# Performance work log

Measured on AMD Instinct MI355X. Metric: run time of the kernel, lower is better.

Reference implementation:

```python
import math
import jax, jax.numpy as jnp
from jax import lax
import numpy as np

D_MODEL = 1024
BATCH = 4
SEQ = 4096
DEPTH = 2

GRID_W = 64
CTX_LEN = 256
HEAD_DIM = 64
ROPE_FREQS = HEAD_DIM // 4
ROPE_THETA = 10000.0
Q_BLOCK = 128
EPS = 1e-6
ATTN_SCALE = HEAD_DIM ** -0.5

FOURIER_GROUP_DIM = 64
FOURIER_GROUPS = (3 * D_MODEL // 8) // FOURIER_GROUP_DIM
FOURIER_WIDTH = FOURIER_GROUPS * FOURIER_GROUP_DIM
DIFF_HEADS = D_MODEL // 256
DIFF_QK_WIDTH = DIFF_HEADS * 2 * HEAD_DIM
DIFF_V_DIM = 2 * HEAD_DIM
DIFF_V_WIDTH = DIFF_HEADS * DIFF_V_DIM
GQA_Q_HEADS = D_MODEL // 128
GQA_GROUP = 4
GQA_KV_HEADS = GQA_Q_HEADS // GQA_GROUP
GQA_Q_WIDTH = GQA_Q_HEADS * HEAD_DIM
GQA_KV_WIDTH = GQA_KV_HEADS * HEAD_DIM
CONV_WIDTH = 3 * D_MODEL // 8
CONV_KERNEL = 31
N_BRANCHES = 4
D_FF = 4 * D_MODEL
N_MOD = 6

KV_SIZES = (DIFF_QK_WIDTH, DIFF_V_WIDTH, GQA_KV_WIDTH, GQA_KV_WIDTH)
REST_SIZES = (FOURIER_WIDTH, DIFF_QK_WIDTH, GQA_Q_WIDTH, 2 * CONV_WIDTH, N_BRANCHES * D_MODEL)
KV_COLS = sum(KV_SIZES)
IN_COLS = KV_COLS + sum(REST_SIZES)


def _split(t, sizes):
    idx = np.cumsum(sizes)[:-1].tolist()
    return jnp.split(t, idx, axis=-1)


def _rms_norm(x, g):
    xf = x.astype(jnp.float32)
    y = xf * lax.rsqrt(jnp.mean(xf * xf, axis=-1, keepdims=True) + EPS)
    return (y * g.astype(jnp.float32)).astype(x.dtype)


def _layer_norm(x, g, b):
    xf = x.astype(jnp.float32)
    mu = jnp.mean(xf, axis=-1, keepdims=True)
    var = jnp.mean(jnp.square(xf - mu), axis=-1, keepdims=True)
    y = (xf - mu) * lax.rsqrt(var + EPS) * g.astype(jnp.float32) + b.astype(jnp.float32)
    return y.astype(x.dtype)


def _modulate(x, g, shift, scale):
    return _rms_norm(x, g) * (1 + scale) + shift


def _axial_rope_tables(seq_len):
    rows = seq_len // GRID_W
    row = jnp.repeat(jnp.arange(rows, dtype=jnp.float32), GRID_W)
    col = jnp.tile(jnp.arange(GRID_W, dtype=jnp.float32), rows)
    inv_freq = ROPE_THETA ** (-jnp.arange(ROPE_FREQS, dtype=jnp.float32) / ROPE_FREQS)
    ang = jnp.stack([row[:, None] * inv_freq, col[:, None] * inv_freq], axis=1)
    return jnp.cos(ang), jnp.sin(ang)


def _apply_rope(x, cos, sin):
    xf = x.astype(jnp.float32).reshape(x.shape[:-1] + (2, 2, ROPE_FREQS))
    bshape = (cos.shape[0],) + (1,) * (x.ndim - 3) + cos.shape[1:]
    cs, sn = cos.reshape(bshape), sin.reshape(bshape)
    re, im = xf[..., 0, :], xf[..., 1, :]
    out = jnp.stack([re * cs - im * sn, im * cs + re * sn], axis=-2)
    return out.reshape(x.shape).astype(x.dtype)


def _kv_heads(kv, k_norm):
    b, l = kv.shape[:2]
    dk, dv, gk, gv = _split(kv, KV_SIZES)
    dk = dk.reshape(b, l, DIFF_HEADS, 2, HEAD_DIM)
    dv = dv.reshape(b, l, DIFF_HEADS, DIFF_V_DIM)
    gk = _rms_norm(gk.reshape(b, l, GQA_KV_HEADS, HEAD_DIM), k_norm)
    gv = gv.reshape(b, l, GQA_KV_HEADS, HEAD_DIM)
    return dk, dv, gk, gv


def _diff_attention(dq, dk, dv, lam):
    s = jnp.einsum('bqhjd,bkhjd->bhjqk', dq, dk).astype(jnp.float32) * ATTN_SCALE
    p = jax.nn.softmax(s, axis=-1)
    a = (p[:, :, 0] - lam * p[:, :, 1]).astype(dv.dtype)
    return jnp.einsum('bhqk,bkhe->bqhe', a, dv)


def _gqa_attention(gq, gk, gv):
    s = jnp.einsum('bqhgd,bkhd->bhgqk', gq, gk).astype(jnp.float32) * ATTN_SCALE
    p = jax.nn.softmax(s, axis=-1).astype(gv.dtype)
    return jnp.einsum('bhgqk,bkhd->bqhgd', p, gv)


def _sweep_query_blocks(fn, qs):
    b, l = qs[0].shape[:2]
    n = l // Q_BLOCK
    def to_blocks(q):
        return jnp.moveaxis(q.reshape((b, n, Q_BLOCK) + q.shape[2:]), 1, 0)
    out = lax.map(lambda qb: fn(*qb), tuple(to_blocks(q) for q in qs))
    def from_blocks(o):
        return jnp.moveaxis(o, 0, 1).reshape((b, l) + o.shape[3:])
    return jax.tree_util.tree_map(from_blocks, out)


def _fourier_mix(u):
    b, l = u.shape[:2]
    ug = u.astype(jnp.float32).reshape(b, l, FOURIER_GROUPS, FOURIER_GROUP_DIM)
    y = jnp.fft.fft2(ug, axes=(1, 3), norm='ortho').real
    return y.reshape(b, l, FOURIER_WIDTH).astype(u.dtype)


def _conformer_conv(u, dw, dw_bias, ln_g, ln_b):
    a, g = jnp.split(u, 2, axis=-1)
    v = a * jax.nn.sigmoid(g)
    y = lax.conv_general_dilated(
        v, dw[:, None, :], window_strides=(1,),
        padding=[(CONV_KERNEL // 2, CONV_KERNEL // 2)],
        dimension_numbers=('NWC', 'WIO', 'NWC'),
        feature_group_count=CONV_WIDTH) + dw_bias
    return jax.nn.silu(_layer_norm(y, ln_g, ln_b))


def _token_mixer(h, kv_ctx, rope, lp, lam, lam_init):
    b, l = h.shape[:2]
    w_in = lp['w_in']
    if rope is None:
        rest = h @ w_in[:, KV_COLS:]
        dk, dv, gk, gv = kv_ctx
    else:
        proj = h @ w_in
        dk, dv, gk, gv = _kv_heads(proj[..., :KV_COLS], lp['k_norm'])
        rest = proj[..., KV_COLS:]
    u_f, dq, gq, u_c, gate_logits = _split(rest, REST_SIZES)
    dq = dq.reshape(b, l, DIFF_HEADS, 2, HEAD_DIM)
    gq = _rms_norm(gq.reshape(b, l, GQA_KV_HEADS, GQA_GROUP, HEAD_DIM), lp['q_norm'])
    if rope is None:
        o_d = _diff_attention(dq, dk, dv, lam)
        o_g = _gqa_attention(gq, gk, gv)
    else:
        cos, sin = rope
        dq, dk = _apply_rope(dq, cos, sin), _apply_rope(dk, cos, sin)
        gq, gk = _apply_rope(gq, cos, sin), _apply_rope(gk, cos, sin)
        cdk, cdv, cgk, cgv = kv_ctx
        dk_all = jnp.concatenate([dk, cdk], axis=1)
        dv_all = jnp.concatenate([dv, cdv], axis=1)
        gk_all = jnp.concatenate([gk, cgk], axis=1)
        gv_all = jnp.concatenate([gv, cgv], axis=1)
        o_d, o_g = _sweep_query_blocks(
            lambda qd, qg: (_diff_attention(qd, dk_all, dv_all, lam), _gqa_attention(qg, gk_all, gv_all)),
            (dq, gq))
    o_d = (_rms_norm(o_d, lp['subln']) * (1.0 - lam_init)).reshape(b, l, DIFF_V_WIDTH)
    o_g = o_g.reshape(b, l, GQA_Q_WIDTH)
    y_f = _fourier_mix(u_f)
    y_c = _conformer_conv(u_c, lp['conv_dw'], lp['conv_dw_bias'], lp['conv_ln_g'], lp['conv_ln_b'])
    g_f, g_d, g_g, g_c = jnp.split(jax.nn.sigmoid(gate_logits), N_BRANCHES, axis=-1)
    merged = (g_f * (y_f @ lp['w_br_fourier']) + g_d * (o_d @ lp['w_br_diff'])
              + g_g * (o_g @ lp['w_br_gqa']) + g_c * (y_c @ lp['w_br_conv']))
    return merged @ lp['w_out']


def _sq_relu_mlp(h, w1, w2):
    return jnp.square(jax.nn.relu(h @ w1)) @ w2


def setup_inputs(seed: int = 0) -> dict:
    key = jax.random.key(seed)
    ks = jax.random.split(key, 32)
    f32 = jnp.float32
    def nrm(k, shape, scale):
        return jax.random.normal(k, shape, f32) * scale
    def gain(k, shape):
        return 1.0 + 0.02 * jax.random.normal(k, shape, f32)
    D = D_MODEL
    return {
        "x": nrm(ks[0], (BATCH, SEQ, D), 1.0),
        "c": nrm(ks[1], (BATCH, D), 1.0),
        "ctx": nrm(ks[2], (BATCH, CTX_LEN, D), 1.0),
        "c_ctx": nrm(ks[3], (D,), 1.0),
        "w_mod": nrm(ks[4], (DEPTH, D, N_MOD * D), 0.5 * D ** -0.5),
        "b_mod": nrm(ks[5], (DEPTH, N_MOD * D), 0.01),
        "g_pre_mix": gain(ks[6], (DEPTH, D)),
        "g_post_mix": gain(ks[7], (DEPTH, D)),
        "g_pre_mlp": gain(ks[8], (DEPTH, D)),
        "g_post_mlp": gain(ks[9], (DEPTH, D)),
        "w_in": nrm(ks[10], (DEPTH, D, IN_COLS), D ** -0.5),
        "q_norm": gain(ks[11], (DEPTH, HEAD_DIM)),
        "k_norm": gain(ks[12], (DEPTH, HEAD_DIM)),
        "diff_lambda": nrm(ks[13], (DEPTH, 4, HEAD_DIM), 0.1),
        "diff_subln": gain(ks[14], (DEPTH, DIFF_V_DIM)),
        "conv_dw": nrm(ks[15], (DEPTH, CONV_KERNEL, CONV_WIDTH), CONV_KERNEL ** -0.5),
        "conv_dw_bias": nrm(ks[16], (DEPTH, CONV_WIDTH), 0.01),
        "conv_ln_g": gain(ks[17], (DEPTH, CONV_WIDTH)),
        "conv_ln_b": nrm(ks[18], (DEPTH, CONV_WIDTH), 0.01),
        "w_br_fourier": nrm(ks[19], (DEPTH, FOURIER_WIDTH, D), FOURIER_WIDTH ** -0.5),
        "w_br_diff": nrm(ks[20], (DEPTH, DIFF_V_WIDTH, D), DIFF_V_WIDTH ** -0.5),
        "w_br_gqa": nrm(ks[21], (DEPTH, GQA_Q_WIDTH, D), GQA_Q_WIDTH ** -0.5),
        "w_br_conv": nrm(ks[22], (DEPTH, CONV_WIDTH, D), CONV_WIDTH ** -0.5),
        "w_out": nrm(ks[23], (DEPTH, D, D), D ** -0.5),
        "w_ff1": nrm(ks[24], (DEPTH, D, D_FF), D ** -0.5),
        "w_ff2": nrm(ks[25], (DEPTH, D_FF, D), D_FF ** -0.5),
    }


def reference(x, c, ctx, c_ctx, w_mod, b_mod, g_pre_mix, g_post_mix, g_pre_mlp, g_post_mlp,
              w_in, q_norm, k_norm, diff_lambda, diff_subln, conv_dw, conv_dw_bias, conv_ln_g, conv_ln_b,
              w_br_fourier, w_br_diff, w_br_gqa, w_br_conv, w_out, w_ff1, w_ff2):
    rope = _axial_rope_tables(x.shape[1])
    xc = ctx
    for l in range(DEPTH):
        lp = {
            'w_in': w_in[l], 'q_norm': q_norm[l], 'k_norm': k_norm[l], 'subln': diff_subln[l],
            'conv_dw': conv_dw[l], 'conv_dw_bias': conv_dw_bias[l],
            'conv_ln_g': conv_ln_g[l], 'conv_ln_b': conv_ln_b[l],
            'w_br_fourier': w_br_fourier[l], 'w_br_diff': w_br_diff[l],
            'w_br_gqa': w_br_gqa[l], 'w_br_conv': w_br_conv[l], 'w_out': w_out[l],
        }
        lam_init = 0.8 - 0.6 * math.exp(-0.3 * l)
        lv = diff_lambda[l].astype(jnp.float32)
        lam = jnp.exp(jnp.sum(lv[0] * lv[1])) - jnp.exp(jnp.sum(lv[2] * lv[3])) + lam_init

        mod_x = (jax.nn.silu(c) @ w_mod[l] + b_mod[l])[:, None, :]
        mod_c = (jax.nn.silu(c_ctx) @ w_mod[l] + b_mod[l])[None, None, :]
        sx1, cx1, gx1, sx2, cx2, gx2 = jnp.split(mod_x, N_MOD, axis=-1)
        sc1, cc1, gc1, sc2, cc2, gc2 = jnp.split(mod_c, N_MOD, axis=-1)

        hc = _modulate(xc, g_pre_mix[l], sc1, cc1)
        kv_ctx = _kv_heads(hc @ w_in[l][:, :KV_COLS], k_norm[l])

        h = _modulate(x, g_pre_mix[l], sx1, cx1)
        x = x + gx1 * _rms_norm(_token_mixer(h, kv_ctx, rope, lp, lam, lam_init), g_post_mix[l])
        hm = _modulate(x, g_pre_mlp[l], sx2, cx2)
        x = x + gx2 * _rms_norm(_sq_relu_mlp(hm, w_ff1[l], w_ff2[l]), g_post_mlp[l])

        if l < DEPTH - 1:
            xc = xc + gc1 * _rms_norm(_token_mixer(hc, kv_ctx, None, lp, lam, lam_init), g_post_mix[l])
            hcm = _modulate(xc, g_pre_mlp[l], sc2, cc2)
            xc = xc + gc2 * _rms_norm(_sq_relu_mlp(hcm, w_ff1[l], w_ff2[l]), g_post_mlp[l])
    return x
```

## Files before the change

kernel.hip:

```cpp
#include <hip/hip_runtime.h>
#include <hip/hip_cooperative_groups.h>
#include <cstdint>
#include <cstdio>
namespace cg = cooperative_groups;

#define LAS __attribute__((address_space(3)))
#define DI __device__ __forceinline__
typedef unsigned short bf16_t;
typedef short bf16x8 __attribute__((ext_vector_type(8)));
typedef short s16x4 __attribute__((ext_vector_type(4)));
typedef float f32x4 __attribute__((ext_vector_type(4)));
typedef float f32x2 __attribute__((ext_vector_type(2)));
typedef float f32x16 __attribute__((ext_vector_type(16)));
typedef unsigned u32x4 __attribute__((ext_vector_type(4)));
typedef unsigned u32x2 __attribute__((ext_vector_type(2)));
typedef __bf16 bf16x2_t __attribute__((ext_vector_type(2)));

DI unsigned pk2(float lo, float hi) { f32x2 v = {lo, hi}; return __builtin_bit_cast(unsigned, __builtin_convertvector(v, bf16x2_t)); }
DI float bflo(unsigned u) { return __uint_as_float(u << 16); }
DI float bfhi(unsigned u) { return __uint_as_float(u & 0xffff0000u); }
DI float sigmoidf_(float x) { return __builtin_amdgcn_rcpf(1.0f + __builtin_amdgcn_exp2f(-1.44269504f * x)); }
DI int tid_() { int t = threadIdx.x; asm volatile("" : "+v"(t)); return t; }
DI float wave_sum(float v) {
#pragma unroll
// ... 545 lines not shown
DI void row_mod_store(const f32x4 (&x)[4], float rstd, const float* gain, const float* shift, const float* scale, bf16_t* hrow, int lane) {
#pragma unroll
    for (int i = 0; i < 4; ++i) { const int c = lane * 4 + 256 * i;
        const f32x4 g = *(const f32x4*)(gain + c), sh = *(const f32x4*)(shift + c), sc = *(const f32x4*)(scale + c);
        float o[4];
#pragma unroll
        for (int j = 0; j < 4; ++j) o[j] = x[i][j] * rstd * g[j] * (1.f + sc[j]) + sh[j];
        *(u32x2*)(hrow + c) = (u32x2){pk2(o[0], o[1]), pk2(o[2], o[3])}; }
}
DI float row_rstd(const f32x4 (&x)[4]) {
    float s = 0.f;
#pragma unroll
    for (int i = 0; i < 4; ++i) s += x[i][0] * x[i][0] + x[i][1] * x[i][1] + x[i][2] * x[i][2] + x[i][3] * x[i][3];
    s = wave_sum(s);
    return __builtin_amdgcn_rsqf(s * (1.0f / 1024.0f) + EPS);
}
DI void rows_first(const Ptrs& P) {
    const int tid = tid_(); const int lane = tid & 63, wv = tid >> 6;
    const float* MOD = (const float*)(P.ws + OFF_MOD);
    for (int row = blockIdx.x * 8 + wv; row < MTOT; row += gridDim.x * 8) {
        const float* xr = row < MLAT ? P.in[I_X] + (size_t)row * D : P.in[I_CTX] + (size_t)(row - MLAT) * D;
        const int mr = row < MLAT ? (row >> 12) : 4;
        f32x4 x[4];
#pragma unroll
        for (int i = 0; i < 4; ++i) x[i] = *(const f32x4*)(xr + lane * 4 + 256 * i);
        const float rstd = row_rstd(x);
        const float* mod = MOD + (size_t)mr * 6144;
        row_mod_store(x, rstd, P.in[I_GPREMIX], mod, mod + 1024, (bf16_t*)(P.ws + OFF_HS) + (size_t)row * D, lane);
    }
}
DI void rows_update(const Ptrs& P, int l, int which  , int nrows) {
    const int tid = tid_(); const int lane = tid & 63, wv = tid >> 6;
    const float* MOD = (const float*)(P.ws + OFF_MOD);
    const bf16_t* Y = (const bf16_t*)(P.ws + A_MIXO);
    const float* gpost = P.in[which ? I_GPOSTMLP : I_GPOSTMIX] + l * D;
    const bool do_h = (which == 0) || (l == 0);
    const int ln = which ? l + 1 : l;
    const float* gnext = which ? P.in[I_GPREMIX] + (do_h ? ln : 0) * D : P.in[I_GPREMLP] + l * D;
    for (int row = blockIdx.x * 8 + wv; row < nrows; row += gridDim.x * 8) {
        const bool lat = row < MLAT;
        const float* xin = lat ? ((l == 0 && which == 0) ? P.in[I_X] + (size_t)row * D : P.out + (size_t)row * D)
                               : ((which == 0) ? P.in[I_CTX] + (size_t)(row - MLAT) * D : (const float*)(P.ws + A_XC) + (size_t)(row - MLAT) * D);
        float* xout = lat ? P.out + (size_t)row * D : (float*)(P.ws + A_XC) + (size_t)(row - MLAT) * D;
        const int mr = lat ? (row >> 12) : 4;
        const float* mod = MOD + ((size_t)l * 5 + mr) * 6144;
        const float* gate = mod + (which ? 5 : 2) * 1024;
        f32x4 x[4], y[4];
#pragma unroll
        for (int i = 0; i < 4; ++i) { x[i] = *(const f32x4*)(xin + lane * 4 + 256 * i);
            const u32x2 yb = *(const u32x2*)(Y + (size_t)row * D + lane * 4 + 256 * i); y[i] = (f32x4){bflo(yb[0]), bfhi(yb[0]), bflo(yb[1]), bfhi(yb[1])}; }
        const float ry = row_rstd(y);
#pragma unroll
        for (int i = 0; i < 4; ++i) { const int c = lane * 4 + 256 * i; const f32x4 gp = *(const f32x4*)(gpost + c), gt = *(const f32x4*)(gate + c);
#pragma unroll
            for (int j = 0; j < 4; ++j) x[i][j] += gt[j] * (y[i][j] * ry * gp[j]);
            *(f32x4*)(xout + c) = x[i]; }
        if (do_h) {
            const float rx = row_rstd(x);
            const float* modn = MOD + ((size_t)ln * 5 + mr) * 6144;
            const float* shiftn = which ? modn : modn + 3 * 1024; const float* scalen = which ? modn + 1024 : modn + 4 * 1024;
            row_mod_store(x, rx, gnext, shiftn, scalen, (bf16_t*)(P.ws + OFF_HS) + (size_t)row * D, lane);
        }
    }
}

constexpr int AK_PITCH = 144;
constexpr int AK_BUF = 64 * AK_PITCH;
constexpr int AV_OFF = 2 * AK_BUF;
#define ATT_BAR() do { __builtin_amdgcn_sched_barrier(0); asm volatile("s_waitcnt lgkmcnt(0)" ::: "memory"); __builtin_amdgcn_s_barrier(); asm volatile("" ::: "memory"); __builtin_amdgcn_sched_barrier(0); } while (0)
DI float max3_(float a, float b, float c) { float d; asm("v_max3_f32 %0, %1, %2, %3" : "=v"(d) : "v"(a), "v"(b), "v"(c)); return d; }
template <int NMB, bool NOMAX = false>
DI void flash_pass(LAS unsigned char* lds, const bf16x8 (&qf)[4], const bf16_t* Kg, int ldk, const bf16_t* Vg, int ldv, int ntiles, f32x16 (&O)[NMB], float& lsum) {
    constexpr int VP = NMB == 4 ? 320 : 192;
    constexpr int VBUF = 64 * VP;
    constexpr int VCH = NMB * 4;
    constexpr int VPT = NMB / 2;
    const int tid = tid_(), lane = tid & 63, g = __builtin_amdgcn_readfirstlane(tid >> 8);
    const int r = lane & 31, h = lane >> 5, i16 = lane & 15, q4 = i16 >> 2, p4 = i16 & 3, blk = (lane >> 4) & 1;
    const int kkey = tid >> 3, kch = tid & 7;
    const unsigned kwoff = kkey * AK_PITCH + kch * 16;
    const unsigned vrd = (4 * h + q4) * VP + 32 * blk + 8 * p4;
    const unsigned krd = r * AK_PITCH + 16 * h;
    const bf16_t* kgp = Kg + (size_t)kkey * ldk + kch * 8;
    unsigned vwoff[VPT]; const bf16_t* vgp[VPT];
#pragma unroll
    for (int p = 0; p < VPT; ++p) { const int idx = tid + p * NTHREADS; vwoff[p] = (idx / VCH) * VP + (idx % VCH) * 16; vgp[p] = Vg + (size_t)(idx / VCH) * ldv + (idx % VCH) * 8; }
    float m_run = -1e30f; lsum = 0.f;
#pragma unroll
    for (int mb = 0; mb < NMB; ++mb)
#pragma unroll
        for (int i = 0; i < 16; ++i) O[mb][i] = 0.f;
    u32x4 kreg, vreg[VPT];
    {
        const u32x4 k0 = *(const u32x4*)kgp, k1 = *(const u32x4*)(kgp + (size_t)64 * ldk);
#pragma unroll
        for (int p = 0; p < VPT; ++p) vreg[p] = *(const u32x4*)vgp[p];
        __syncthreads();
        *(LAS u32x4*)(lds + kwoff) = k0; *(LAS u32x4*)(lds + AK_BUF + kwoff) = k1;
#pragma unroll
        for (int p = 0; p < VPT; ++p) *(LAS u32x4*)(lds + AV_OFF + vwoff[p]) = vreg[p];
    }
    __syncthreads();
    kreg = *(const u32x4*)(kgp + (size_t)(ntiles > 2 ? 128 : 0) * ldk);
#pragma unroll
    for (int p = 0; p < VPT; ++p) vreg[p] = *(const u32x4*)(vgp[p] + (size_t)64 * ldv);
    f32x16 S0, S1;
#pragma unroll
    for (int i = 0; i < 16; ++i) { S0[i] = 0.f; S1[i] = 0.f; }
#pragma unroll
    for (int c = 0; c < 4; ++c) {
        const bf16x8 a0 = *(const LAS bf16x8*)(lds + krd + 32 * c);
        const bf16x8 a1 = *(const LAS bf16x8*)(lds + krd + 32 * AK_PITCH + 32 * c);
        S0 = __builtin_amdgcn_mfma_f32_32x32x16_bf16(a0, qf[c], S0, 0, 0, 0);
        S1 = __builtin_amdgcn_mfma_f32_32x32x16_bf16(a1, qf[c], S1, 0, 0, 0);
    }
    if (g == 1) ATT_BAR();
    for (int t = 0; t < ntiles; ++t) {
        const int sv = t + g;
        if (sv >= 1) {
            if (sv < ntiles) {
#pragma unroll
                for (int p = 0; p < VPT; ++p) *(LAS u32x4*)(lds + AV_OFF + (sv & 1) * VBUF + vwoff[p]) = vreg[p]; }
            if (sv + 1 < ntiles) *(LAS u32x4*)(lds + ((sv + 1) & 1) * AK_BUF + kwoff) = kreg;
        }
        if (sv + 1 < ntiles) {
#pragma unroll
            for (int p = 0; p < VPT; ++p) vreg[p] = *(const u32x4*)(vgp[p] + (size_t)(sv + 1) * 64 * ldv); }
        if (sv + 2 < ntiles) kreg = *(const u32x4*)(kgp + (size_t)(sv + 2) * 64 * ldk);
        if constexpr (!NOMAX) {
        float mx = max3_(S0[0], S1[0], S0[1]), mx2 = max3_(S1[1], S0[2], S1[2]);
#pragma unroll
        for (int i = 3; i < 15; i += 2) { mx = max3_(mx, S0[i], S1[i]); mx2 = max3_(mx2, S0[i + 1], S1[i + 1]); }
        mx = max3_(mx, S0[15], S1[15]);
        mx = max3_(mx, mx2, mx2);
        { const u32x2 sw = __builtin_amdgcn_permlane32_swap(__float_as_uint(mx), __float_as_uint(mx), false, false);
          mx = max3_(__uint_as_float(sw[0]), __uint_as_float(sw[1]), m_run); }
        const float m_new = mx;
        if (__builtin_amdgcn_ballot_w64(m_new > m_run) != 0ull) {
            const float alpha = __builtin_amdgcn_exp2f(m_run - m_new);
            lsum *= alpha;
#pragma unroll
            for (int mb = 0; mb < NMB; ++mb)
#pragma unroll
                for (int i = 0; i < 16; ++i) O[mb][i] *= alpha;
            m_run = m_new;
        }
        }
#pragma unroll
        for (int i = 0; i < 16; ++i) { if constexpr (NOMAX) { S0[i] = __builtin_amdgcn_exp2f(S0[i]); S1[i] = __builtin_amdgcn_exp2f(S1[i]); } else { S0[i] = __builtin_amdgcn_exp2f(S0[i] - m_run); S1[i] = __builtin_amdgcn_exp2f(S1[i] - m_run); } }
        f32x2 ps2 = (f32x2){0.f, 0.f};
#pragma unroll
        for (int i = 0; i < 8; ++i) { ps2 += (f32x2){S0[2 * i], S0[2 * i + 1]}; ps2 += (f32x2){S1[2 * i], S1[2 * i + 1]}; }
        lsum += ps2.x + ps2.y;
        bf16x8 pf[4];
#pragma unroll
        for (int cp = 0; cp < 2; ++cp) {
            u32x4 w0, w1;
#pragma unroll
            for (int q = 0; q < 4; ++q) { w0[q] = pk2(S0[8 * cp + 2 * q], S0[8 * cp + 2 * q + 1]); w1[q] = pk2(S1[8 * cp + 2 * q], S1[8 * cp + 2 * q + 1]); }
            pf[cp] = __builtin_bit_cast(bf16x8, w0); pf[2 + cp] = __builtin_bit_cast(bf16x8, w1);
        }
        ATT_BAR();
        {
            const LAS unsigned char* Vb = lds + AV_OFF + (t & 1) * VBUF + vrd;
            const LAS unsigned char* Kb = lds + ((t + 1) & 1) * AK_BUF + krd;
            const bool qk = t + 1 < ntiles;
            bf16x8 kf[8], va[NMB], vb[NMB];
#define ATT_LDV(dst, kc) do { _Pragma("unroll") for (int mb = 0; mb < NMB; ++mb) { \
                const s16x4 lo_ = __builtin_amdgcn_ds_read_tr16_b64_v4i16((LAS s16x4*)(Vb + (16 * (kc)) * VP + 64 * mb)); \
                const s16x4 hi_ = __builtin_amdgcn_ds_read_tr16_b64_v4i16((LAS s16x4*)(Vb + (16 * (kc) + 8) * VP + 64 * mb)); \
                dst[mb] = __builtin_shufflevector(lo_, hi_, 0, 1, 2, 3, 4, 5, 6, 7); } } while (0)
#define ATT_PV(srcv, kc) do { _Pragma("unroll") for (int mb = 0; mb < NMB; ++mb) O[mb] = __builtin_amdgcn_mfma_f32_32x32x16_bf16(srcv[mb], pf[kc], O[mb], 0, 0, 0); } while (0)
            if (qk) {
#pragma unroll
                for (int c = 0; c < 4; ++c) { kf[2 * c] = *(const LAS bf16x8*)(Kb + 32 * c); kf[2 * c + 1] = *(const LAS bf16x8*)(Kb + 32 * AK_PITCH + 32 * c); }
            }
            ATT_LDV(va, 0);
            __builtin_amdgcn_sched_barrier(0);
            if (qk) {
#pragma unroll
                for (int i = 0; i < 16; ++i) { S0[i] = 0.f; S1[i] = 0.f; }
#pragma unroll
                for (int c = 0; c < 4; ++c) {
                    S0 = __builtin_amdgcn_mfma_f32_32x32x16_bf16(kf[2 * c], qf[c], S0, 0, 0, 0);
                    S1 = __builtin_amdgcn_mfma_f32_32x32x16_bf16(kf[2 * c + 1], qf[c], S1, 0, 0, 0);
                }
            }
            ATT_LDV(vb, 1);
            __builtin_amdgcn_sched_barrier(0);
            ATT_PV(va, 0);
            ATT_LDV(va, 2);
            __builtin_amdgcn_sched_barrier(0);
            ATT_PV(vb, 1);
            ATT_LDV(vb, 3);
            __builtin_amdgcn_sched_barrier(0);
            ATT_PV(va, 2);
            ATT_PV(vb, 3);
#undef ATT_LDV
#undef ATT_PV
        }
        ATT_BAR();
    }
    if (g == 0) ATT_BAR();
    lsum += __shfl_xor(lsum, 32);
}

DI void diff_unit(LAS unsigned char* lds, const Ptrs& P, int l, int b, int hd, int qrow0, int key0, int ntiles, float lam, float lam_init) {
    const int tid = tid_(); const int lane = tid & 63, wv = tid >> 6, r = lane & 31, h = lane >> 5;
    bf16_t* BRQ = (bf16_t*)(P.ws + A_BRQ);
    const bf16_t* DK = (const bf16_t*)(P.ws + A_DK) + (size_t)(b * LKV + key0) * 512 + hd * 128;
    const bf16_t* DV = (const bf16_t*)(P.ws + A_DV) + (size_t)(b * LKV + key0) * 512 + hd * 128;
    bf16_t* qp = BRQ + (size_t)(qrow0 + wv * 32 + r) * KBR + 384 + hd * 128;
    bf16x8 q0[4], q1[4];
#pragma unroll
    for (int c = 0; c < 4; ++c) { q0[c] = *(const bf16x8*)(qp + 16 * c + 8 * h); q1[c] = *(const bf16x8*)(qp + 64 + 16 * c + 8 * h); }
    f32x16 O[4]; float l0;
    const unsigned* nrm = (const unsigned*)(P.ws + OFF_CTL) + 32 + 2 * l;
    const float bnd = 2.04f * sqrtf(__uint_as_float(__hip_atomic_load(nrm, __ATOMIC_RELAXED, __HIP_MEMORY_SCOPE_AGENT)) * __uint_as_float(__hip_atomic_load(nrm + 1, __ATOMIC_RELAXED, __HIP_MEMORY_SCOPE_AGENT)));
    const bool small = __builtin_amdgcn_readfirstlane((int)(bnd < 60.0f)) != 0;
    if (small) flash_pass<4, true>(lds, q0, DK, 512, DV, 512, ntiles, O, l0); else
    flash_pass<4>(lds, q0, DK, 512, DV, 512, ntiles, O, l0);
    { const float inv = 1.0f / l0;
#pragma unroll
      for (int mb = 0; mb < 4; ++mb)
#pragma unroll
          for (int g = 0; g < 4; ++g) { const int dv = 32 * mb + 8 * g + 4 * h;
              *(u32x2*)(qp + dv) = (u32x2){pk2(O[mb][4 * g] * inv, O[mb][4 * g + 1] * inv), pk2(O[mb][4 * g + 2] * inv, O[mb][4 * g + 3] * inv)}; } }
    if (small) flash_pass<4, true>(lds, q1, DK + 64, 512, DV, 512, ntiles, O, l0); else
    flash_pass<4>(lds, q1, DK + 64, 512, DV, 512, ntiles, O, l0);
    { const float s1 = lam / l0; float ss = 0.f;
#pragma unroll
      for (int mb = 0; mb < 4; ++mb)
#pragma unroll
          for (int g = 0; g < 4; ++g) { const int dv = 32 * mb + 8 * g + 4 * h; const u32x2 o0 = *(const u32x2*)(qp + dv);
              const float a0 = bflo(o0[0]) - s1 * O[mb][4 * g], a1 = bfhi(o0[0]) - s1 * O[mb][4 * g + 1], a2 = bflo(o0[1]) - s1 * O[mb][4 * g + 2], a3 = bfhi(o0[1]) - s1 * O[mb][4 * g + 3];
              O[mb][4 * g] = a0; O[mb][4 * g + 1] = a1; O[mb][4 * g + 2] = a2; O[mb][4 * g + 3] = a3; ss += a0 * a0 + a1 * a1 + a2 * a2 + a3 * a3; }
      ss += __shfl_xor(ss, 32);
      const float rs = __builtin_amdgcn_rsqf(ss * (1.0f / 128.0f) + EPS) * (1.0f - lam_init);
      const float* sg = P.in[I_SUBLN] + l * 128;
#pragma unroll
      for (int mb = 0; mb < 4; ++mb)
#pragma unroll
          for (int g = 0; g < 4; ++g) { const int dv = 32 * mb + 8 * g + 4 * h; const f32x4 gg = *(const f32x4*)(sg + dv);
              *(u32x2*)(qp + dv) = (u32x2){pk2(O[mb][4 * g] * rs * gg[0], O[mb][4 * g + 1] * rs * gg[1]), pk2(O[mb][4 * g + 2] * rs * gg[2], O[mb][4 * g + 3] * rs * gg[3])}; }
    }
}
DI void gqa_unit(LAS unsigned char* lds, const Ptrs& P, int l, int b, int qh, int qrow0, int key0, int ntiles) {
    const int tid = tid_(); const int lane = tid & 63, wv = tid >> 6, r = lane & 31, h = lane >> 5;
    bf16_t* BRQ = (bf16_t*)(P.ws + A_BRQ);
    const int kvh = qh >> 2;
    const bf16_t* GK = (const bf16_t*)(P.ws + A_GK) + (size_t)(b * LKV + key0) * 128 + kvh * 64;
    const bf16_t* GV = (const bf16_t*)(P.ws + A_GV) + (size_t)(b * LKV + key0) * 128 + kvh * 64;
    bf16_t* qp = BRQ + (size_t)(qrow0 + wv * 32 + r) * KBR + 896 + qh * 64;
    bf16x8 q0[4];
#pragma unroll
    for (int c = 0; c < 4; ++c) q0[c] = *(const bf16x8*)(qp + 16 * c + 8 * h);
    f32x16 O[2]; float l0;
    float mq = fabsf(P.in[I_QNORM][l * 64 + lane]), mk = fabsf(P.in[I_KNORM][l * 64 + lane]);
#pragma unroll
    for (int o = 32; o >= 1; o >>= 1) { mq = fmaxf(mq, __shfl_xor(mq, o)); mk = fmaxf(mk, __shfl_xor(mk, o)); }
    const bool small = __builtin_amdgcn_readfirstlane((int)(64.0f * QSCALE * 1.02f * mq * mk < 60.0f)) != 0;
    if (small) flash_pass<2, true>(lds, q0, GK, 128, GV, 128, ntiles, O, l0);
    else flash_pass<2, false>(lds, q0, GK, 128, GV, 128, ntiles, O, l0);
    const float inv = 1.0f / l0;
#pragma unroll
    for (int mb = 0; mb < 2; ++mb)
#pragma unroll
        for (int g = 0; g < 4; ++g) { const int dv = 32 * mb + 8 * g + 4 * h;
            *(u32x2*)(qp + dv) = (u32x2){pk2(O[mb][4 * g] * inv, O[mb][4 * g + 1] * inv), pk2(O[mb][4 * g + 2] * inv, O[mb][4 * g + 3] * inv)}; }
}

DI void conv_unit(LAS unsigned char* lds, const Ptrs& P, int l, int m0, int s0, int Ls) {
    const int tid = tid_(), lane = tid & 63, wv = tid >> 6;
    LAS bf16_t* vs = (LAS bf16_t*)lds;
    LAS float* wsm = (LAS float*)(lds + 94 * 384 * 2);
    const bf16_t* V = (const bf16_t*)(P.ws + A_V);
    __syncthreads();
    for (int idx = tid; idx < 94 * 48; idx += NTHREADS) { const int rr = idx / 48, ch = idx % 48; const int row = m0 - 15 + rr;
        u32x4 v = (u32x4){0u, 0u, 0u, 0u};
        if (row >= s0 && row < s0 + Ls) v = *(const u32x4*)(V + (size_t)row * 384 + ch * 8);
        *(LAS u32x4*)(vs + rr * 384 + ch * 8) = v; }
    const float* dw = P.in[I_CONVDW] + (size_t)l * 31 * 384;
    for (int idx = tid; idx < 31 * 384; idx += NTHREADS) wsm[idx] = dw[idx];
    __syncthreads();
    const float* bias = P.in[I_CONVB] + l * 384; const float* lg = P.in[I_CONVLNG] + l * 384; const float* lb = P.in[I_CONVLNB] + l * 384;
    const int c0 = lane * 6;
    bf16_t* BRQ = (bf16_t*)(P.ws + A_BRQ);
    float a[8][6];
#pragma unroll
    for (int tt = 0; tt < 8; ++tt)
#pragma unroll
        for (int c = 0; c < 6; ++c) a[tt][c] = bias[c0 + c];
    const LAS bf16_t* vbase = vs + (wv * 8) * 384 + c0;
#pragma unroll 1
    for (int j = 0; j < 31; ++j) {
        const LAS float* wp = wsm + j * 384 + c0;
        const f32x2 w01 = *(const LAS f32x2*)wp, w23 = *(const LAS f32x2*)(wp + 2), w45 = *(const LAS f32x2*)(wp + 4);
#pragma unroll
        for (int tt = 0; tt < 8; ++tt) {
            const LAS unsigned* vp = (const LAS unsigned*)(vbase + (tt + j) * 384);
            const unsigned v0 = vp[0], v1 = vp[1], v2 = vp[2];
            a[tt][0] += w01.x * bflo(v0); a[tt][1] += w01.y * bfhi(v0); a[tt][2] += w23.x * bflo(v1); a[tt][3] += w23.y * bfhi(v1); a[tt][4] += w45.x * bflo(v2); a[tt][5] += w45.y * bfhi(v2);
        }
    }
    float lgv[6], lbv[6];
#pragma unroll
    for (int c = 0; c < 6; ++c) { lgv[c] = lg[c0 + c]; lbv[c] = lb[c0 + c]; }
#pragma unroll
    for (int tt = 0; tt < 8; ++tt) {
        float s = a[tt][0] + a[tt][1] + a[tt][2] + a[tt][3] + a[tt][4] + a[tt][5];
        s = wave_sum(s);
        const float mu = s * (1.0f / 384.0f);
        float q = 0.f;
#pragma unroll
        for (int c = 0; c < 6; ++c) { const float d = a[tt][c] - mu; q += d * d; }
        q = wave_sum(q);
        const float rs = __builtin_amdgcn_rsqf(q * (1.0f / 384.0f) + EPS);
        float o[6];
#pragma unroll
        for (int c = 0; c < 6; ++c) { const float y = (a[tt][c] - mu) * rs * lgv[c] + lbv[c]; o[c] = y * sigmoidf_(y); }
        unsigned* dst = (unsigned*)(BRQ + (size_t)(m0 + wv * 8 + tt) * KBR + 1408 + c0);
        dst[0] = pk2(o[0], o[1]); dst[1] = pk2(o[2], o[3]); dst[2] = pk2(o[4], o[5]);
    }
}


#define XB_TMO      128
#define XB_XCNT(j)  (256  + 64 * (j))
#define XB_XSUB(j)  (1280 + 64 * (j))
#define XB_XGEN(j)  (2304 + 64 * (j))
#define XB_TOP      3328
#define XB_TOPGEN   3392
#define XCD_BAR_WORDS 3456
#define XB_SPIN_CAP (1u << 20)
DI unsigned xb_ld(unsigned* p)              { return __hip_atomic_load(p, __ATOMIC_RELAXED, __HIP_MEMORY_SCOPE_AGENT); }
DI unsigned xb_add(unsigned* p, unsigned v) { return __hip_atomic_fetch_add(p, v, __ATOMIC_RELAXED, __HIP_MEMORY_SCOPE_AGENT); }
DI unsigned xb_xcc_id() { return (unsigned)__builtin_amdgcn_s_getreg((3 << 11) | 20) & 0xFu; }
#define XB_SPIN(cond, bar) do { unsigned _sp = 0; while (cond) { __builtin_amdgcn_s_sleep(1); \
    if ((++_sp & 255u) == 0u) { if (xb_ld(&(bar)[XB_TMO])) break; if (_sp > XB_SPIN_CAP) { atomicAdd(&(bar)[XB_TMO], 1u); break; } } } } while (0)
struct XcdBarrier { unsigned* bar; unsigned x; volatile LAS unsigned* st; };
DI XcdBarrier xcd_barrier_post(unsigned* bar, volatile LAS unsigned* st) {
    XcdBarrier b; b.bar = bar; b.x = xb_xcc_id(); b.st = st;
    if (threadIdx.x == 0) (void)xb_add(&bar[XB_XCNT(b.x)], 1u);
    return b;
}
DI void xcd_barrier_complete(unsigned* bar, unsigned x, unsigned& nloc, unsigned& nx) {
    const unsigned G = gridDim.x * gridDim.y * gridDim.z;
    unsigned sum, cnt, mine, sp = 0u;
    for (;;) {
        sum = 0u; cnt = 0u; mine = 0u;
#pragma unroll
        for (unsigned j = 0; j < 16; ++j) { const unsigned c = xb_ld(&bar[XB_XCNT(j)]); sum += c; cnt += (c > 0u) ? 1u : 0u; mine = (j == x) ? c : mine; }
// ... 14 lines not shown
        const unsigned old = xb_add(&bar[XB_XSUB(b.x)], 1u);
        const unsigned gen = old / nloc;
        if (old + 1u == (gen + 1u) * nloc) {
            __builtin_amdgcn_fence(__ATOMIC_RELEASE, "agent");
            asm volatile("s_waitcnt vmcnt(0)" ::: "memory");
            const unsigned og = xb_add(&bar[XB_TOP], 1u);
            const unsigned tg = og / nx;
            if (og + 1u == (tg + 1u) * nx) xb_add(&bar[XB_TOPGEN], 1u);
            else XB_SPIN(xb_ld(&bar[XB_TOPGEN]) == tg, bar);
            __builtin_amdgcn_fence(__ATOMIC_ACQUIRE, "agent");
            xb_add(&bar[XB_XGEN(b.x)], 1u);
            asm volatile("s_waitcnt vmcnt(0)" ::: "memory");
        } else {
            XB_SPIN(xb_ld(&bar[XB_XGEN(b.x)]) == gen, bar);
            __builtin_amdgcn_fence(__ATOMIC_ACQUIRE, "agent");
            asm volatile("s_waitcnt vmcnt(0)" ::: "memory");
        }
    }
    __syncthreads();
}

struct KArgs { Ptrs p; int ph_lo, ph_hi; };

__global__ void __launch_bounds__(NTHREADS, 2) fwd_mega(KArgs args) {
    extern __shared__ __attribute__((aligned(16))) unsigned char lds_raw[];
    LAS unsigned char* lds = (LAS unsigned char*)lds_raw;
    cg::grid_group grid = cg::this_grid();
    const Ptrs& P = args.p;
    unsigned char* ws = P.ws;
    const int tid = threadIdx.x, bid = blockIdx.x, G = gridDim.x;
    unsigned* ctl = (unsigned*)(ws + OFF_CTL);
    float* misc = (float*)(ws + OFF_MISC);
    int ph = 0;
    if (args.ph_hi < 0) grid.sync();
    volatile LAS unsigned* xst = (volatile LAS unsigned*)(lds + 131072 + 16);
    if (tid == 0) { xst[0] = 0u; xst[1] = 0u; }
    __syncthreads();
    { const XcdBarrier xb0 = xcd_barrier_post((unsigned*)(ws + OFF_BAR), xst); if (tid == 0) xst[2] = xb0.x; }
    __syncthreads();
#define PHASE_BEGIN if (ph >= args.ph_lo && ph < args.ph_hi) {
#define PHASE_END(dosync_) if ((dosync_) && ph + 1 < args.ph_hi) { XcdBarrier xb_; xb_.bar = (unsigned*)(args.p.ws + OFF_BAR); xb_.st = (volatile LAS unsigned*)(lds + 131072 + 16); xb_.x = xb_.st[2]; xcd_barrier(xb_); } } ++ph;

    PHASE_BEGIN
        if (bid == 0) {
            if (tid < 64) ctl[tid] = 0u;
            if (tid < 2) { const float* lv = P.in[I_LAMBDA] + tid * 256; float s0 = 0.f, s1 = 0.f;
                for (int i = 0; i < 64; ++i) { s0 += lv[i] * lv[64 + i]; s1 += lv[128 + i] * lv[192 + i]; }
                const float li = 0.8f - 0.6f * expf(-0.3f * (float)tid);
                misc[tid * 2] = expf(s0) - expf(s1) + li; misc[tid * 2 + 1] = li; }
            for (int i = tid; i < 64 * 16; i += NTHREADS) { const int pos = i >> 4, f = i & 15; const float inv = powf(10000.0f, -(float)f / 16.0f); const float ang = (float)pos * inv;
                ((f32x2*)(ws + OFF_ROPE))[i] = (f32x2){cosf(ang), sinf(ang)}; }
        }
        mod_gemv(lds, P, bid, G);
        conv_win(lds, P, 0, bid, G);
        gen_dft(lds, ws, bid, G, true);
    PHASE_END(true)
    PHASE_BEGIN
        rows_first(P);
    PHASE_END(true)

    for (int l = 0; l < 2; ++l) {
        const int nMt = l == 0 ? 68 : 64;
        PHASE_BEGIN
            RectSched S{(const char*)(ws + OFF_HS), (const char*)(ws + OFF_WINT), (size_t)256 * D * 2, (size_t)256 * D * 2, 16, G, bid, nMt, 15, 64, l == 0 ? 0 : 4, 5};
            EpiInA E{ws, P.in[I_QNORM] + l * 64, P.in[I_KNORM] + l * 64, lds + 131072 + 256, ctl + 32 + 2 * l};
            pg8::gemm_phase(lds, D, D, S, E);
        PHASE_END(true)
        PHASE_BEGIN
            fourier_fold(ws, bid, G);
        PHASE_END(true)
        PHASE_BEGIN
            if (bid < 96) {
                OneSched S; S.have = true; S.u.pm = bid & 15; S.u.pn = bid >> 4; S.u.nt = 64;
                S.u.A = (const char*)(ws + A_DFT) + (size_t)S.u.pm * 256 * 4096 * 2; S.u.B = (const char*)(ws + A_FTF) + (size_t)S.u.pn * 256 * 4096 * 2;
                EpiFourier E{(bf16_t*)(ws + A_BRQ), 0, SEQ, 1.0f / 512.0f};
                pg8::gemm_phase(lds, 4096, 4096, S, E);
            } else if (l == 0 && bid < 102) {
                OneSched S; S.have = true; S.u.pm = 0; S.u.pn = bid - 96; S.u.nt = 8;
                S.u.A = (const char*)(ws + OFF_DFTC); S.u.B = (const char*)(ws + A_FTC) + (size_t)S.u.pn * 256 * 512 * 2;
                EpiFourier E{(bf16_t*)(ws + A_BRQ), MLAT, LC, 1.0f / 128.0f};
                pg8::gemm_phase(lds, 512, 512, S, E);
            }
            {
                const float lam = misc[l * 2], lam_init = misc[l * 2 + 1];
                const int n_diff = 32, n_gqa = 64, n_cd = l == 0 ? 2 : 0, n_cg = l == 0 ? 4 : 0, n_conv = l == 0 ? 34 : 32;
                const int total = n_diff + n_gqa + n_cd + n_cg + n_conv;
                volatile LAS int* slot = (volatile LAS int*)(lds + 131072);
                for (int dx = 0; dx < 8; ++dx) {
                    const int x = (bid + dx) & 7;
                    for (;;) {
                        __syncthreads();
                        if (tid == 0) *slot = (int)atomicAdd(ctl + l * 8 + x, 1u);
                        __syncthreads();
                        int it = *slot;
                        if (it >= total) break;
                        if (it < n_diff) { const int pi = 2 * x + (it >> 4), b = pi >> 2, hd = pi & 3, qb = it & 15; diff_unit(lds, P, l, b, hd, b * SEQ + qb * 256, 0, LKV / 64, lam, lam_init); continue; }
                        it -= n_diff;
                        if (it < n_gqa) { const int b = x >> 1, qh = (x & 1) * 4 + (it >> 4), qb = it & 15; gqa_unit(lds, P, l, b, qh, b * SEQ + qb * 256, 0, LKV / 64); continue; }
                        it -= n_gqa;
                        if (it < n_cd) { const int pi = 2 * x + it, b = pi >> 2, hd = pi & 3; diff_unit(lds, P, l, b, hd, MLAT + b * LC, SEQ, LC / 64, lam, lam_init); continue; }
                        it -= n_cd;
                        if (it < n_cg) { const int b = x >> 1, qh = (x & 1) * 4 + it; gqa_unit(lds, P, l, b, qh, MLAT + b * LC, SEQ, LC / 64); continue; }
                        it -= n_cg;
                        { const int m0 = (x * n_conv + it) * 64; int s0, Ls; if (m0 < MLAT) { s0 = m0 & ~4095; Ls = SEQ; } else { s0 = MLAT + ((m0 - MLAT) & ~255); Ls = LC; }
                          conv_unit(lds, P, l, m0, s0, Ls); }
                    }
                }
                __syncthreads();
            }
        PHASE_END(true)
        PHASE_BEGIN
            {
                bf16_t* wbr = (bf16_t*)(ws + A_WBRT);
                convT(lds, P.in[I_WBRF] + (size_t)l * 384 * D, D, 384, wbr, KBR, D, MapId{0}, bid, G);
                convT(lds, P.in[I_WBRD] + (size_t)l * 512 * D, D, 512, wbr + 384, KBR, D, MapId{0}, (bid + 48) % G, G);
                convT(lds, P.in[I_WBRG] + (size_t)l * 512 * D, D, 512, wbr + 896, KBR, D, MapId{0}, (bid + 112) % G, G);
                convT(lds, P.in[I_WBRC] + (size_t)l * 384 * D, D, 384, wbr + 1408, KBR, D, MapId{0}, (bid + 176) % G, G);
                convT(lds, P.in[I_WOUT] + (size_t)l * D * D, D, D, (bf16_t*)(ws + A_WOUTT), D, D, MapId{0}, (bid + 224) % G, G);
                __syncthreads();
            }
            RectSched S{(const char*)(ws + OFF_HS), (const char*)(ws + OFF_WINT) + (size_t)3840 * D * 2, (size_t)256 * D * 2, (size_t)256 * D * 2, 16, G, bid, nMt, 16, 0, 0, 0};
            EpiBf16<1> E{(bf16_t*)(ws + A_G), 4096};
            pg8::gemm_phase(lds, D, D, S, E);
        PHASE_END(true)
        PHASE_BEGIN
            RectSched S{(const char*)(ws + A_BRQ), (const char*)(ws + A_WBRT), (size_t)256 * KBR * 2, (size_t)256 * KBR * 2, 28, G, bid, nMt, 4, 0, 0, 0};
            EpiBranch E{(const bf16_t*)(ws + A_G), (bf16_t*)(ws + OFF_HS)};
            pg8::gemm_phase(lds, KBR, KBR, S, E);
        PHASE_END(true)
        PHASE_BEGIN
            RectSched S{(const char*)(ws + OFF_HS), (const char*)(ws + A_WOUTT), (size_t)256 * D * 2, (size_t)256 * D * 2, 16, G, bid, nMt, 4, 0, 0, 0};
            EpiBf16<0> E{(bf16_t*)(ws + A_MIXO), D};
            pg8::gemm_phase(lds, D, D, S, E);
        PHASE_END(true)
        PHASE_BEGIN
            rows_update(P, l, 0, l == 0 ? MTOT : MLAT);
            convT(lds, P.in[I_WFF1] + (size_t)l * D * DFF, DFF, D, (bf16_t*)(ws + A_WFF1T), D, DFF, MapId{0}, bid, G);
            convT(lds, P.in[I_WFF2] + (size_t)l * DFF * D, D, DFF, (bf16_t*)(ws + A_WFF2T), DFF, D, MapId{0}, bid, G);
        PHASE_END(true)
        PHASE_BEGIN
            RectSched S{(const char*)(ws + OFF_HS), (const char*)(ws + A_WFF1T), (size_t)256 * D * 2, (size_t)256 * D * 2, 16, G, bid, nMt, 16, 0, 0, 0};
            EpiBf16<2> E{(bf16_t*)(ws + A_FF), DFF};
            pg8::gemm_phase(lds, D, D, S, E);
        PHASE_END(true)
        PHASE_BEGIN
            RectSched S{(const char*)(ws + A_FF), (const char*)(ws + A_WFF2T), (size_t)256 * DFF * 2, (size_t)256 * DFF * 2, 64, G, bid, nMt, 4, 0, 0, 0};
            EpiBf16<0> E{(bf16_t*)(ws + A_MIXO), D};
            pg8::gemm_phase(lds, DFF, DFF, S, E);
        PHASE_END(true)
        PHASE_BEGIN
            rows_update(P, l, 1, l == 0 ? MTOT : MLAT);
            if (l == 0) { conv_win(lds, P, 1, bid, G); gen_dft(lds, ws, bid, G, false); }
        PHASE_END(l == 0)
    }
}

extern "C" void kernel_launch(void* const* d_in, const int* in_sizes, int n_in, void* d_out, int out_size, void* d_ws, size_t ws_size, hipStream_t stream) {
    static int grid = 0;
    if (grid == 0) {
        if (n_in != 26 || ws_size < WS_END) { fprintf(stderr, "kernel_launch: unexpected inputs (%d) or workspace (%zu < %zu)\n", n_in, ws_size, (size_t)WS_END); grid = -1; return; }
        int dev = 0, cus = 0, per_cu = 0;
        (void)hipGetDevice(&dev);
        (void)hipDeviceGetAttribute(&cus, hipDeviceAttributeMultiprocessorCount, dev);
        if (hipFuncSetAttribute((const void*)fwd_mega, hipFuncAttributeMaxDynamicSharedMemorySize, LDS_BYTES) != hipSuccess) { fprintf(stderr, "hipFuncSetAttribute failed\n"); grid = -1; return; }
        if (hipOccupancyMaxActiveBlocksPerMultiprocessor(&per_cu, (const void*)fwd_mega, NTHREADS, LDS_BYTES) != hipSuccess || per_cu < 1) { fprintf(stderr, "occupancy query: %d\n", per_cu); per_cu = 1; }
        (void)hipGetLastError();
        grid = cus * per_cu;
        if (grid > 256) grid = 256;
    }
    if (grid < 0) return;
    KArgs a{};
    for (int i = 0; i < 26; ++i) a.p.in[i] = (const float*)d_in[i];
    a.p.out = (float*)d_out; a.p.ws = (unsigned char*)d_ws;
#ifndef PROBE_RANGES
#define PROBE_RANGES {0, 1000}
#endif
    static const int ranges[][2] = { PROBE_RANGES };
    const int nr = (int)(sizeof(ranges) / sizeof(ranges[0]));
    for (int i = 0; i < nr; ++i) {
        if (i > 0) (void)hipMemsetAsync((char*)d_ws + OFF_CTL, 0, 256, stream);
        (void)hipMemsetAsync((char*)d_ws + OFF_BAR, 0, 16384, stream);
        a.ph_lo = ranges[i][0]; a.ph_hi = ranges[i][1];
        void* kargs[] = {&a};
        hipError_t e = hipLaunchCooperativeKernel((const void*)fwd_mega, dim3(grid), dim3(NTHREADS), kargs, LDS_BYTES, stream);
        if (e != hipSuccess) fprintf(stderr, "cooperative launch failed: %s (grid %d)\n", hipGetErrorString(e), grid);
// ... 3 lines not shown
```

Measured before the change: 2.901 ms.

## Pair two GQA query heads per work unit to share K/V tiles

Adds a GQA attention pass that handles two query heads of the same KV group in one unit. Each K/V tile is loaded into LDS once and reused for both heads, which halves K/V traffic and halves the number of GQA work items in the dynamic scheduler. The pass skips the running-max softmax rescale, so it is used only when a bound computed from the QK-norm gains says scores cannot overflow; otherwise it falls back to two single-head units. It also replaces the per-thread V address arrays with base-plus-stride macros to reduce register use.

```diff
diff --git a/kernel.hip b/kernel.hip
--- a/kernel.hip
+++ b/kernel.hip
@@ -651,9 +651,10 @@
     const unsigned vrd = (4 * h + q4) * VP + 32 * blk + 8 * p4;
     const unsigned krd = r * AK_PITCH + 16 * h;
     const bf16_t* kgp = Kg + (size_t)kkey * ldk + kch * 8;
-    unsigned vwoff[VPT]; const bf16_t* vgp[VPT];
-#pragma unroll
-    for (int p = 0; p < VPT; ++p) { const int idx = tid + p * NTHREADS; vwoff[p] = (idx / VCH) * VP + (idx % VCH) * 16; vgp[p] = Vg + (size_t)(idx / VCH) * ldv + (idx % VCH) * 8; }
+    const unsigned vwoff0 = (tid / VCH) * VP + (tid % VCH) * 16; const bf16_t* vgp0 = Vg + (size_t)(tid / VCH) * ldv + (tid % VCH) * 8;
+    constexpr int VKS = NTHREADS / VCH;
+#define vwoff_(p) (vwoff0 + (p) * VKS * VP)
+#define vgp_(p) (vgp0 + (size_t)(p) * VKS * ldv)
     float m_run = -1e30f; lsum = 0.f;
 #pragma unroll
     for (int mb = 0; mb < NMB; ++mb)
@@ -663,16 +664,16 @@
     {
         const u32x4 k0 = *(const u32x4*)kgp, k1 = *(const u32x4*)(kgp + (size_t)64 * ldk);
 #pragma unroll
-        for (int p = 0; p < VPT; ++p) vreg[p] = *(const u32x4*)vgp[p];
+        for (int p = 0; p < VPT; ++p) vreg[p] = *(const u32x4*)vgp_(p);
         __syncthreads();
         *(LAS u32x4*)(lds + kwoff) = k0; *(LAS u32x4*)(lds + AK_BUF + kwoff) = k1;
 #pragma unroll
-        for (int p = 0; p < VPT; ++p) *(LAS u32x4*)(lds + AV_OFF + vwoff[p]) = vreg[p];
+        for (int p = 0; p < VPT; ++p) *(LAS u32x4*)(lds + AV_OFF + vwoff_(p)) = vreg[p];
     }
     __syncthreads();
     kreg = *(const u32x4*)(kgp + (size_t)(ntiles > 2 ? 128 : 0) * ldk);
 #pragma unroll
-    for (int p = 0; p < VPT; ++p) vreg[p] = *(const u32x4*)(vgp[p] + (size_t)64 * ldv);
+    for (int p = 0; p < VPT; ++p) vreg[p] = *(const u32x4*)(vgp_(p) + (size_t)64 * ldv);
     f32x16 S0, S1;
 #pragma unroll
     for (int i = 0; i < 16; ++i) { S0[i] = 0.f; S1[i] = 0.f; }
@@ -689,12 +690,12 @@
         if (sv >= 1) {
             if (sv < ntiles) {
 #pragma unroll
-                for (int p = 0; p < VPT; ++p) *(LAS u32x4*)(lds + AV_OFF + (sv & 1) * VBUF + vwoff[p]) = vreg[p]; }
+                for (int p = 0; p < VPT; ++p) *(LAS u32x4*)(lds + AV_OFF + (sv & 1) * VBUF + vwoff_(p)) = vreg[p]; }
             if (sv + 1 < ntiles) *(LAS u32x4*)(lds + ((sv + 1) & 1) * AK_BUF + kwoff) = kreg;
         }
         if (sv + 1 < ntiles) {
 #pragma unroll
-            for (int p = 0; p < VPT; ++p) vreg[p] = *(const u32x4*)(vgp[p] + (size_t)(sv + 1) * 64 * ldv); }
+            for (int p = 0; p < VPT; ++p) vreg[p] = *(const u32x4*)(vgp_(p) + (size_t)(sv + 1) * 64 * ldv); }
         if (sv + 2 < ntiles) kreg = *(const u32x4*)(kgp + (size_t)(sv + 2) * 64 * ldk);
         if constexpr (!NOMAX) {
         float mx = max3_(S0[0], S1[0], S0[1]), mx2 = max3_(S1[1], S0[2], S1[2]);
@@ -773,6 +774,8 @@
     if (g == 0) ATT_BAR();
     lsum += __shfl_xor(lsum, 32);
 }
+#undef vwoff_
+#undef vgp_
 
 DI void diff_unit(LAS unsigned char* lds, const Ptrs& P, int l, int b, int hd, int qrow0, int key0, int ntiles, float lam, float lam_init) {
     const int tid = tid_(); const int lane = tid & 63, wv = tid >> 6, r = lane & 31, h = lane >> 5;
@@ -837,6 +840,108 @@
 #pragma unroll
         for (int g = 0; g < 4; ++g) { const int dv = 32 * mb + 8 * g + 4 * h;
             *(u32x2*)(qp + dv) = (u32x2){pk2(O[mb][4 * g] * inv, O[mb][4 * g + 1] * inv), pk2(O[mb][4 * g + 2] * inv, O[mb][4 * g + 3] * inv)}; }
+}
+
+DI void gqa_pair_pass(LAS unsigned char* lds, const bf16x8 (&qf)[2][4], const bf16_t* Kg, const bf16_t* Vg, int ntiles, f32x16 (&O)[2][2], float (&lsum)[2]) {
+    constexpr int VP = 192, VBUF = 64 * VP;
+    const int tid = tid_(), lane = tid & 63;
+    const int r = lane & 31, h = lane >> 5, i16 = lane & 15, q4 = i16 >> 2, p4 = i16 & 3, blk = (lane >> 4) & 1;
+    const int kkey = tid >> 3, kch = tid & 7;
+    const unsigned kwoff = kkey * AK_PITCH + kch * 16, vwoff = kkey * VP + kch * 16;
+    const unsigned vrd = (4 * h + q4) * VP + 32 * blk + 8 * p4, krd = r * AK_PITCH + 16 * h;
+    const bf16_t* kgp = Kg + (size_t)kkey * 128 + kch * 8; const bf16_t* vgp = Vg + (size_t)kkey * 128 + kch * 8;
+#pragma unroll
+    for (int hh = 0; hh < 2; ++hh) { lsum[hh] = 0.f;
+#pragma unroll
+        for (int mb = 0; mb < 2; ++mb)
+#pragma unroll
+            for (int i = 0; i < 16; ++i) O[hh][mb][i] = 0.f; }
+    u32x4 kreg = *(const u32x4*)kgp, vreg = *(const u32x4*)vgp;
+    __syncthreads();
+    *(LAS u32x4*)(lds + kwoff) = kreg; *(LAS u32x4*)(lds + AV_OFF + vwoff) = vreg;
+    kreg = *(const u32x4*)(kgp + (size_t)64 * 128); vreg = *(const u32x4*)(vgp + (size_t)64 * 128);
+    __syncthreads();
+    for (int t = 0; t < ntiles; ++t) {
+        if (t + 1 < ntiles) { *(LAS u32x4*)(lds + ((t + 1) & 1) * AK_BUF + kwoff) = kreg; *(LAS u32x4*)(lds + AV_OFF + ((t + 1) & 1) * VBUF + vwoff) = vreg; }
+        if (t + 2 < ntiles) { kreg = *(const u32x4*)(kgp + (size_t)(t + 2) * 64 * 128); vreg = *(const u32x4*)(vgp + (size_t)(t + 2) * 64 * 128); }
+        const LAS unsigned char* Kb = lds + (t & 1) * AK_BUF + krd;
+        const LAS unsigned char* Vb = lds + AV_OFF + (t & 1) * VBUF + vrd;
+        f32x16 S[2][2];
+#pragma unroll
+        for (int hh = 0; hh < 2; ++hh)
+#pragma unroll
+            for (int kb = 0; kb < 2; ++kb)
+#pragma unroll
+                for (int i = 0; i < 16; ++i) S[hh][kb][i] = 0.f;
+#pragma unroll
+        for (int cg2 = 0; cg2 < 2; ++cg2) {
+            bf16x8 kf[4];
+#pragma unroll
+            for (int cc = 0; cc < 2; ++cc) { const int c = 2 * cg2 + cc; kf[2 * cc] = *(const LAS bf16x8*)(Kb + 32 * c); kf[2 * cc + 1] = *(const LAS bf16x8*)(Kb + 32 * AK_PITCH + 32 * c); }
+#pragma unroll
+            for (int cc = 0; cc < 2; ++cc)
+#pragma unroll
+                for (int hh = 0; hh < 2; ++hh) {
+                    S[hh][0] = __builtin_amdgcn_mfma_f32_32x32x16_bf16(kf[2 * cc], qf[hh][2 * cg2 + cc], S[hh][0], 0, 0, 0);
+                    S[hh][1] = __builtin_amdgcn_mfma_f32_32x32x16_bf16(kf[2 * cc + 1], qf[hh][2 * cg2 + cc], S[hh][1], 0, 0, 0);
+                }
+            __builtin_amdgcn_sched_barrier(0);
+        }
+        __builtin_amdgcn_sched_barrier(0);
+        bf16x8 pf[2][4];
+#pragma unroll
+        for (int hh = 0; hh < 2; ++hh) {
+#pragma unroll
+            for (int i = 0; i < 16; ++i) { S[hh][0][i] = __builtin_amdgcn_exp2f(S[hh][0][i]); S[hh][1][i] = __builtin_amdgcn_exp2f(S[hh][1][i]); }
+            f32x2 ps2 = (f32x2){0.f, 0.f};
+#pragma unroll
+            for (int i = 0; i < 8; ++i) { ps2 += (f32x2){S[hh][0][2 * i], S[hh][0][2 * i + 1]}; ps2 += (f32x2){S[hh][1][2 * i], S[hh][1][2 * i + 1]}; }
+            lsum[hh] += ps2.x + ps2.y;
+#pragma unroll
+            for (int cp = 0; cp < 2; ++cp) {
+                u32x4 w0, w1;
+#pragma unroll
+                for (int q = 0; q < 4; ++q) { w0[q] = pk2(S[hh][0][8 * cp + 2 * q], S[hh][0][8 * cp + 2 * q + 1]); w1[q] = pk2(S[hh][1][8 * cp + 2 * q], S[hh][1][8 * cp + 2 * q + 1]); }
+                pf[hh][cp] = __builtin_bit_cast(bf16x8, w0); pf[hh][2 + cp] = __builtin_bit_cast(bf16x8, w1);
+            }
+        }
+        __builtin_amdgcn_sched_barrier(0);
+#pragma unroll
+        for (int kc = 0; kc < 4; ++kc)
+#pragma unroll
+            for (int mb = 0; mb < 2; ++mb) {
+                const s16x4 lo = __builtin_amdgcn_ds_read_tr16_b64_v4i16((LAS s16x4*)(Vb + (16 * kc) * VP + 64 * mb));
+                const s16x4 hi = __builtin_amdgcn_ds_read_tr16_b64_v4i16((LAS s16x4*)(Vb + (16 * kc + 8) * VP + 64 * mb));
+                const bf16x8 a = __builtin_shufflevector(lo, hi, 0, 1, 2, 3, 4, 5, 6, 7);
+#pragma unroll
+                for (int hh = 0; hh < 2; ++hh) O[hh][mb] = __builtin_amdgcn_mfma_f32_32x32x16_bf16(a, pf[hh][kc], O[hh][mb], 0, 0, 0);
+            }
+        ATT_BAR();
+    }
+#pragma unroll
+    for (int hh = 0; hh < 2; ++hh) lsum[hh] += __shfl_xor(lsum[hh], 32);
+}
+DI void gqa_pair_unit(LAS unsigned char* lds, const Ptrs& P, int l, int b, int qh, int qrow0, int key0, int ntiles) {
+    const int tid = tid_(); const int lane = tid & 63, wv = tid >> 6, r = lane & 31, h = lane >> 5;
+    bf16_t* BRQ = (bf16_t*)(P.ws + A_BRQ);
+    const int kvh = qh >> 2;
+    const bf16_t* GK = (const bf16_t*)(P.ws + A_GK) + (size_t)(b * LKV + key0) * 128 + kvh * 64;
+    const bf16_t* GV = (const bf16_t*)(P.ws + A_GV) + (size_t)(b * LKV + key0) * 128 + kvh * 64;
+    bf16_t* qp = BRQ + (size_t)(qrow0 + wv * 32 + r) * KBR + 896 + qh * 64;
+    bf16x8 qf[2][4];
+#pragma unroll
+    for (int hh = 0; hh < 2; ++hh)
+#pragma unroll
+        for (int c = 0; c < 4; ++c) qf[hh][c] = *(const bf16x8*)(qp + hh * 64 + 16 * c + 8 * h);
+    f32x16 O[2][2]; float ls[2];
+    gqa_pair_pass(lds, qf, GK, GV, ntiles, O, ls);
+#pragma unroll
+    for (int hh = 0; hh < 2; ++hh) { const float inv = 1.0f / ls[hh];
+#pragma unroll
+        for (int mb = 0; mb < 2; ++mb)
+#pragma unroll
+            for (int g = 0; g < 4; ++g) { const int dv = 32 * mb + 8 * g + 4 * h;
+                *(u32x2*)(qp + hh * 64 + dv) = (u32x2){pk2(O[hh][mb][4 * g] * inv, O[hh][mb][4 * g + 1] * inv), pk2(O[hh][mb][4 * g + 2] * inv, O[hh][mb][4 * g + 3] * inv)}; } }
 }
 
 DI void conv_unit(LAS unsigned char* lds, const Ptrs& P, int l, int m0, int s0, int Ls) {
@@ -1017,8 +1122,13 @@
                 pg8::gemm_phase(lds, 512, 512, S, E);
             }
             {
-                const float lam = misc[l * 2], lam_init = misc[l * 2 + 1];
-                const int n_diff = 32, n_gqa = 64, n_cd = l == 0 ? 2 : 0, n_cg = l == 0 ? 4 : 0, n_conv = l == 0 ? 34 : 32;
+                const float lam = __uint_as_float(__builtin_amdgcn_readfirstlane(__float_as_uint(misc[l * 2]))), lam_init = __uint_as_float(__builtin_amdgcn_readfirstlane(__float_as_uint(misc[l * 2 + 1])));
+                bool gsmall;
+                { float mq = fabsf(P.in[I_QNORM][l * 64 + (tid & 63)]), mk = fabsf(P.in[I_KNORM][l * 64 + (tid & 63)]);
+#pragma unroll
+                  for (int o = 32; o >= 1; o >>= 1) { mq = fmaxf(mq, __shfl_xor(mq, o)); mk = fmaxf(mk, __shfl_xor(mk, o)); }
+                  gsmall = __builtin_amdgcn_readfirstlane((int)(64.0f * QSCALE * 1.02f * mq * mk < 60.0f)) != 0; }
+                const int n_diff = 32, n_gqa = 32, n_cd = l == 0 ? 2 : 0, n_cg = l == 0 ? 2 : 0, n_conv = l == 0 ? 34 : 32;
                 const int total = n_diff + n_gqa + n_cd + n_cg + n_conv;
                 volatile LAS int* slot = (volatile LAS int*)(lds + 131072);
                 for (int dx = 0; dx < 8; ++dx) {
@@ -1031,11 +1141,19 @@
                         if (it >= total) break;
                         if (it < n_diff) { const int pi = 2 * x + (it >> 4), b = pi >> 2, hd = pi & 3, qb = it & 15; diff_unit(lds, P, l, b, hd, b * SEQ + qb * 256, 0, LKV / 64, lam, lam_init); continue; }
                         it -= n_diff;
-                        if (it < n_gqa) { const int b = x >> 1, qh = (x & 1) * 4 + (it >> 4), qb = it & 15; gqa_unit(lds, P, l, b, qh, b * SEQ + qb * 256, 0, LKV / 64); continue; }
+                        if (it < n_gqa) { const int b = x >> 1, qh = (x & 1) * 4 + 2 * (it >> 4), qb = it & 15; if (gsmall) gqa_pair_unit(lds, P, l, b, qh, b * SEQ + qb * 256, 0, LKV / 64);
+                            else {
+#pragma nounroll
+                                for (int hh = 0; hh < 2; ++hh) gqa_unit(lds, P, l, b, qh + hh, b * SEQ + qb * 256, 0, LKV / 64); }
+                            continue; }
                         it -= n_gqa;
                         if (it < n_cd) { const int pi = 2 * x + it, b = pi >> 2, hd = pi & 3; diff_unit(lds, P, l, b, hd, MLAT + b * LC, SEQ, LC / 64, lam, lam_init); continue; }
                         it -= n_cd;
-                        if (it < n_cg) { const int b = x >> 1, qh = (x & 1) * 4 + it; gqa_unit(lds, P, l, b, qh, MLAT + b * LC, SEQ, LC / 64); continue; }
+                        if (it < n_cg) { const int b = x >> 1, qh = (x & 1) * 4 + 2 * it; if (gsmall) gqa_pair_unit(lds, P, l, b, qh, MLAT + b * LC, SEQ, LC / 64);
+                            else {
+#pragma nounroll
+                                for (int hh = 0; hh < 2; ++hh) gqa_unit(lds, P, l, b, qh + hh, MLAT + b * LC, SEQ, LC / 64); }
+                            continue; }
                         it -= n_cg;
                         { const int m0 = (x * n_conv + it) * 64; int s0, Ls; if (m0 < MLAT) { s0 = m0 & ~4095; Ls = SEQ; } else { s0 = MLAT + ((m0 - MLAT) & ~255); Ls = LC; }
                           conv_unit(lds, P, l, m0, s0, Ls); }
```

Measured after the change: 2.876 ms. No clear change (-0.9%).
